# Kernel tuning notes

Measured on AMD Instinct MI355X. Metric: run time of the kernel, lower is better.

Reference implementation:

```python
"""Hybrid chunk-causal streaming-encoder trunk, DEPTH consecutive residual layers.

Inputs : x (BATCH, SEQ, D_MODEL) float32 plus all learned parameters (per-layer stacks).
Output : (BATCH, SEQ, D_MODEL), the residual stream after DEPTH layers, with the meta tokens dropped.

The 16 learned meta tokens are prepended, so the working length is L = N_META + SEQ.
Even layers: pre-RMSNorm -> ONE combined input projection whose columns are split between
  [RG-LRU recurrent branch | RG-LRU GeLU gate | FoX q | FoX k | FoX v | FoX forget logits].
  The head-group outputs are concatenated and passed through ONE output projection. Then pre-RMSNorm -> SwiGLU.
Odd layers : pre-RMSNorm -> multi-scale retention (chunkwise-recurrent form, chunk-causal), then pre-RMSNorm -> SwiGLU.
"""
import jax, jax.numpy as jnp
from jax import lax

D_MODEL = 4096
BATCH = 4
SEQ = 4096
DEPTH = 2

CHUNK = 64
N_META = 16
Q_BLOCK = 128
RMS_EPS = 1e-6

LRU_WIDTH = D_MODEL // 2
LRU_BLOCKS = 16
LRU_BLOCK_DIM = LRU_WIDTH // LRU_BLOCKS
CONV_WIDTH = 4
LRU_C = 8.0
FOX_HEADS = 16
FOX_HEAD_DIM = (D_MODEL // 2) // FOX_HEADS
FOX_WIDTH = FOX_HEADS * FOX_HEAD_DIM
AB_IN = 2 * LRU_WIDTH + 3 * FOX_WIDTH + FOX_HEADS
AB_MIX = LRU_WIDTH + FOX_WIDTH

RET_HEADS = 16
RET_QK_DIM = D_MODEL // RET_HEADS
RET_V_DIM = 2 * D_MODEL // RET_HEADS
RET_QK_WIDTH = RET_HEADS * RET_QK_DIM
RET_V_WIDTH = RET_HEADS * RET_V_DIM
RET_IN = 2 * RET_QK_WIDTH + 2 * RET_V_WIDTH
ROPE_BASE = 10000.0

D_FF = -(-8 * D_MODEL // (3 * 256)) * 256

N_EVEN = (DEPTH + 1) // 2
N_ODD = DEPTH // 2


def rms_norm(x, g):
    xf = x.astype(jnp.float32)
    y = xf * lax.rsqrt(jnp.mean(xf * xf, axis=-1, keepdims=True) + RMS_EPS)
    return (y * g.astype(jnp.float32)).astype(x.dtype)


def swiglu(x, w_gate, w_up, w_down):
    return (jax.nn.silu(x @ w_gate) * (x @ w_up)) @ w_down


def causal_depthwise_conv(x, w, b):
    L = x.shape[1]
    K = w.shape[0]
    xp = jnp.pad(x, ((0, 0), (K - 1, 0), (0, 0)))
    y = b
    for j in range(K):
        y = y + xp[:, j:j + L] * w[j]
    return y


def rg_lru(x, w_a, b_a, w_x, b_x, lam):
    Bsz, L, C = x.shape
    xb = x.reshape(Bsz, L, LRU_BLOCKS, LRU_BLOCK_DIM)
    r = jax.nn.sigmoid(jnp.einsum('blnc,ncd->blnd', xb, w_a).reshape(Bsz, L, C) + b_a)
    i = jax.nn.sigmoid(jnp.einsum('blnc,ncd->blnd', xb, w_x).reshape(Bsz, L, C) + b_x)
    log_a = -LRU_C * jax.nn.softplus(-lam.astype(jnp.float32)) * r.astype(jnp.float32)
    a = jnp.exp(log_a)
    gated_x = jnp.sqrt(-jnp.expm1(2.0 * log_a)) * (i * x).astype(jnp.float32)

    def combine(p, q):
        a1, b1 = p
        a2, b2 = q
        return a1 * a2, a2 * b1 + b2

    _, h = lax.associative_scan(combine, (a, gated_x), axis=1)
    return h.astype(x.dtype)


def forgetting_attention(q, k, v, f_logit):
    Bsz, L, H, Dh = q.shape
    log_f = jax.nn.log_sigmoid(f_logit.astype(jnp.float32))
    cum = jnp.cumsum(log_f, axis=1).transpose(0, 2, 1)
    n_blocks = -(-L // Q_BLOCK)
    pad = n_blocks * Q_BLOCK - L
    qp = jnp.pad(q, ((0, 0), (0, pad), (0, 0), (0, 0)))
    cq = jnp.pad(cum, ((0, 0), (0, 0), (0, pad)))
    scale = Dh ** -0.5
    key_pos = jnp.arange(L)

    def block(i):
        start = i * Q_BLOCK
        qb = lax.dynamic_slice_in_dim(qp, start, Q_BLOCK, axis=1)
        cb = lax.dynamic_slice_in_dim(cq, start, Q_BLOCK, axis=2)
        s = jnp.einsum('bqhd,bkhd->bhqk', qb, k).astype(jnp.float32) * scale
        s = s + cb[..., None] - cum[:, :, None, :]
        qpos = start + jnp.arange(Q_BLOCK)
        s = jnp.where(key_pos[None, :] <= qpos[:, None], s, -jnp.inf)
        p = jax.nn.softmax(s, axis=-1).astype(v.dtype)
        return jnp.einsum('bhqk,bkhd->bqhd', p, v)

    out = lax.map(block, jnp.arange(n_blocks))
    out = out.transpose(1, 0, 2, 3, 4).reshape(Bsz, n_blocks * Q_BLOCK, H, Dh)
    return out[:, :L]


def lru_fox_mixer(h, w_in, b_f, conv_w, conv_b, w_a, b_a, w_x, b_x, lam, q_norm, k_norm, w_out):
    Bsz, L, _ = h.shape
    z = h @ w_in
    cuts = [LRU_WIDTH, 2 * LRU_WIDTH, 2 * LRU_WIDTH + FOX_WIDTH,
            2 * LRU_WIDTH + 2 * FOX_WIDTH, 2 * LRU_WIDTH + 3 * FOX_WIDTH]
    x_lru, gate, q, k, v, f = jnp.split(z, cuts, axis=-1)
    x_lru = causal_depthwise_conv(x_lru, conv_w, conv_b)
    y_lru = rg_lru(x_lru, w_a, b_a, w_x, b_x, lam) * jax.nn.gelu(gate)
    q = rms_norm(q.reshape(Bsz, L, FOX_HEADS, FOX_HEAD_DIM), q_norm)
    k = rms_norm(k.reshape(Bsz, L, FOX_HEADS, FOX_HEAD_DIM), k_norm)
    v = v.reshape(Bsz, L, FOX_HEADS, FOX_HEAD_DIM)
    y_fox = forgetting_attention(q, k, v, f + b_f).reshape(Bsz, L, FOX_WIDTH)
    return jnp.concatenate([y_lru, y_fox.astype(y_lru.dtype)], axis=-1) @ w_out


def rotary(x, pos):
    half = x.shape[-1] // 2
    inv = ROPE_BASE ** (-jnp.arange(half, dtype=jnp.float32) / half)
    ang = pos[:, None].astype(jnp.float32) * inv[None, :]
    cos = jnp.cos(ang)[None, :, None, :]
    sin = jnp.sin(ang)[None, :, None, :]
    xf = x.astype(jnp.float32)
    x1, x2 = xf[..., :half], xf[..., half:]
    return jnp.concatenate([x1 * cos - x2 * sin, x1 * sin + x2 * cos], axis=-1).astype(x.dtype)


def retention_mixer(h, w_in, ret_norm, w_out):
    Bsz, L, _ = h.shape
    z = h @ w_in
    q, k, v, g = jnp.split(z, [RET_QK_WIDTH, 2 * RET_QK_WIDTH, 2 * RET_QK_WIDTH + RET_V_WIDTH], axis=-1)
    pos = jnp.arange(L)
    q = rotary(q.reshape(Bsz, L, RET_HEADS, RET_QK_DIM), pos)
    k = rotary(k.reshape(Bsz, L, RET_HEADS, RET_QK_DIM), pos) * (RET_QK_DIM ** -0.5)
    v = v.reshape(Bsz, L, RET_HEADS, RET_V_DIM)
    lead = (-N_META) % CHUNK
    padw = ((0, 0), (lead, 0), (0, 0), (0, 0))
    Lp = L + lead
    n_chunks = Lp // CHUNK

    def to_chunks(t):
        return jnp.pad(t, padw).reshape(Bsz, n_chunks, CHUNK, RET_HEADS, -1).transpose(1, 0, 3, 2, 4)

    qc, kc, vc = to_chunks(q), to_chunks(k), to_chunks(v)
    log_gamma = jnp.log(1.0 - 2.0 ** (-5.0 - jnp.arange(RET_HEADS, dtype=jnp.float32)))
    idx = jnp.arange(CHUNK, dtype=jnp.float32)
    intra_decay = jnp.exp(log_gamma[:, None, None] * jnp.abs(idx[:, None] - idx[None, :]))
    q_decay = jnp.exp(log_gamma[:, None] * (idx + 1.0))[..., None]
    k_decay = jnp.exp(log_gamma[:, None] * (CHUNK - 1.0 - idx))[..., None]
    chunk_decay = jnp.exp(log_gamma * CHUNK)[:, None, None]

    def step(S, inp):
        qb, kb, vb = inp
        s = jnp.einsum('bhcd,bhmd->bhcm', qb, kb) * intra_decay
        o = jnp.einsum('bhcm,bhme->bhce', s, vb) + jnp.einsum('bhcd,bhde->bhce', qb * q_decay, S)
        S = S * chunk_decay + jnp.einsum('bhmd,bhme->bhde', kb * k_decay, vb)
        return S, o

    S0 = jnp.zeros((Bsz, RET_HEADS, RET_QK_DIM, RET_V_DIM), jnp.float32)
    _, o = lax.scan(step, S0, (qc, kc, vc))
    o = o.transpose(1, 0, 3, 2, 4).reshape(Bsz, Lp, RET_HEADS, RET_V_DIM)[:, lead:]
    o = rms_norm(o, ret_norm.reshape(RET_HEADS, RET_V_DIM)).reshape(Bsz, L, RET_V_WIDTH).astype(h.dtype)
    return (jax.nn.silu(g) * o) @ w_out


def setup_inputs(seed: int = 0) -> dict:
    key = jax.random.key(seed)
    ks = jax.random.split(key, 24)
    f32 = jnp.float32

    def nrm(k, shape, fan_in):
        return jax.random.normal(k, shape, f32) * (fan_in ** -0.5)

    def gain(k, shape):
        return 1.0 + 0.01 * jax.random.normal(k, shape, f32)

    def small(k, shape):
        return 0.01 * jax.random.normal(k, shape, f32)

    a0 = jax.random.uniform(ks[11], (N_EVEN, LRU_WIDTH), f32, 0.9, 0.999)
    p = a0 ** (1.0 / LRU_C)
    lam = jnp.log(p) - jnp.log1p(-p)
    return {
        "x": jax.random.normal(ks[0], (BATCH, SEQ, D_MODEL), f32),
        "meta_tokens": jax.random.normal(ks[1], (N_META, D_MODEL), f32),
        "ab_norm": gain(ks[2], (N_EVEN, D_MODEL)),
        "ab_w_in": nrm(ks[3], (N_EVEN, D_MODEL, AB_IN), D_MODEL),
        "ab_b_f": 2.0 + 0.1 * jax.random.normal(ks[4], (N_EVEN, FOX_HEADS), f32),
        "ab_conv_w": nrm(ks[5], (N_EVEN, CONV_WIDTH, LRU_WIDTH), CONV_WIDTH),
        "ab_conv_b": small(ks[6], (N_EVEN, LRU_WIDTH)),
        "ab_w_a": nrm(ks[7], (N_EVEN, LRU_BLOCKS, LRU_BLOCK_DIM, LRU_BLOCK_DIM), LRU_BLOCK_DIM),
        "ab_b_a": small(ks[8], (N_EVEN, LRU_WIDTH)),
        "ab_w_x": nrm(ks[9], (N_EVEN, LRU_BLOCKS, LRU_BLOCK_DIM, LRU_BLOCK_DIM), LRU_BLOCK_DIM),
        "ab_b_x": small(ks[10], (N_EVEN, LRU_WIDTH)),
        "ab_lambda": lam,
        "ab_q_norm": gain(ks[12], (N_EVEN, FOX_HEAD_DIM)),
        "ab_k_norm": gain(ks[13], (N_EVEN, FOX_HEAD_DIM)),
        "ab_w_out": nrm(ks[14], (N_EVEN, AB_MIX, D_MODEL), AB_MIX),
        "c_norm": gain(ks[15], (N_ODD, D_MODEL)),
        "c_w_in": nrm(ks[16], (N_ODD, D_MODEL, RET_IN), D_MODEL),
        "c_ret_norm": gain(ks[17], (N_ODD, RET_V_WIDTH)),
        "c_w_out": nrm(ks[18], (N_ODD, RET_V_WIDTH, D_MODEL), RET_V_WIDTH),
        "ffn_norm": gain(ks[19], (DEPTH, D_MODEL)),
        "ffn_w_gate": nrm(ks[20], (DEPTH, D_MODEL, D_FF), D_MODEL),
        "ffn_w_up": nrm(ks[21], (DEPTH, D_MODEL, D_FF), D_MODEL),
        "ffn_w_down": nrm(ks[22], (DEPTH, D_FF, D_MODEL), D_FF),
    }


def reference(x, meta_tokens, ab_norm, ab_w_in, ab_b_f, ab_conv_w, ab_conv_b, ab_w_a, ab_b_a,
              ab_w_x, ab_b_x, ab_lambda, ab_q_norm, ab_k_norm, ab_w_out, c_norm, c_w_in,
              c_ret_norm, c_w_out, ffn_norm, ffn_w_gate, ffn_w_up, ffn_w_down):
    Bsz = x.shape[0]
    meta = jnp.broadcast_to(meta_tokens[None].astype(x.dtype), (Bsz, N_META, D_MODEL))
    h = jnp.concatenate([meta, x], axis=1)
    for layer in range(DEPTH):
        j = layer // 2
        if layer % 2 == 0:
            h = h + lru_fox_mixer(rms_norm(h, ab_norm[j]), ab_w_in[j], ab_b_f[j], ab_conv_w[j],
                                  ab_conv_b[j], ab_w_a[j], ab_b_a[j], ab_w_x[j], ab_b_x[j],
                                  ab_lambda[j], ab_q_norm[j], ab_k_norm[j], ab_w_out[j])
        else:
            h = h + retention_mixer(rms_norm(h, c_norm[j]), c_w_in[j], c_ret_norm[j], c_w_out[j])
        h = h + swiglu(rms_norm(h, ffn_norm[layer]), ffn_w_gate[layer], ffn_w_up[layer], ffn_w_down[layer])
    return h[:, N_META:]
```

## Files before the change

kernel.hip:

```cpp
#include <hip/hip_runtime.h>
#include <cstdio>
#include <cstdint>
#ifndef MK_PER_PHASE
#define MK_PER_PHASE 0
#endif
constexpr int DM = 4096, NB = 4, SEQ = 4096, NMETA = 16, LSEQ = NMETA + SEQ;
constexpr int MTOK = NB * SEQ;
constexpr int MMETA = MTOK;
constexpr int MP = 65 * 256;
constexpr int LRU_W = 2048, FOX_H = 16, FOX_D = 128, AB_IN = 10256, AB_Z = 10240;
constexpr int RET_H = 16, RET_QK = 256, RET_V = 512, RET_IN = 24576, RET_VW = 8192;
constexpr int DFF = 11008;
constexpr float RMS_EPS = 1e-6f;
namespace pg8 {
#define PG8_LAS __attribute__((address_space(3)))
typedef unsigned short bf16_t;
typedef short bf16x8 __attribute__((ext_vector_type(8)));
typedef float f32x4 __attribute__((ext_vector_type(4)));
typedef unsigned u32x4 __attribute__((ext_vector_type(4)));
constexpr int BM = 256, BK = 64, HALF = 128, HTB = HALF * BK * 2  , STAGE_BYTES = 8 * HTB, NXCD = 8, WGM = 8;

__host__ __device__ __forceinline__ int lds_byte(int r, int c) { const int st = (r >> 4) * 2 + (c >> 5), rr = r & 15, cc = c & 31, ob = rr * 64 + cc * 2; return st * 1024 + (ob ^ (((ob >> 9) & 1) << 5)); }
__host__ __device__ __forceinline__ void stage_rc(int b, int& R, int& C) { const int st = b / 1024, sb = b % 1024, swz = sb ^ (((sb >> 9) & 1) << 5); R = (st >> 1) * 16 + swz / 64; C = (st & 1) * 32 + (swz % 64) / 2; }
__host__ __device__ __forceinline__ int perm32(int rho) { const int n = rho >> 4, i = rho & 15; return 8 * (i >> 2) + 4 * n + (i & 3); }

struct Unit { int pm, pn, kb, kn; };
struct Gemm { const bf16_t* A; const bf16_t* Bt; int M, N, K; };

struct StaticOrder {
    int nM, nN, nwg, G, c, ntk;
    __host__ __device__ void init(int M, int N, int K, int G_, int c_) { nM = M / BM; nN = N / BM; nwg = nM * nN; G = G_; c = c_; ntk = K / BK; }
    __host__ __device__ bool next(int i, Unit& u) const {
        const long L = (long)i * G + c; if (L >= nwg) return false;
        int wgid = (int)L; { const int q = nwg / NXCD, r = nwg % NXCD, xcd = wgid % NXCD, off = wgid / NXCD; wgid = (xcd < r ? xcd * (q + 1) : r * (q + 1) + (xcd - r) * q) + off; }
        const int nig = WGM * nN, gid = wgid / nig, fm = gid * WGM, gsz = (nM - fm) < WGM ? (nM - fm) : WGM;
        u.pm = fm + ((wgid % nig) % gsz); u.pn = (wgid % nig) / gsz; u.kb = 0; u.kn = ntk; return true;
    }
    __device__ __forceinline__ void a_ready(const Unit&) const {}
    __device__ __forceinline__ void done(const Unit&) const {}
};

struct SplitMetaOrder : StaticOrder {
    int nreg, nsplit; unsigned* ticket; volatile PG8_LAS unsigned* flag;
    __device__ void init2(int N, int K, int G_, int c_, unsigned* ticket_, volatile PG8_LAS unsigned* flag_) { init(64 * BM, N, K, G_, c_); nreg = nwg; nsplit = 16; ticket = ticket_; flag = flag_; }
    __device__ bool next(int i, Unit& u) const {
        const long L = (long)i * G + c;
        if (L < nreg) return StaticOrder::next(i, u);
        const int x = (int)(L - nreg); if (x >= nsplit * nN) return false;
        const int s = x % nsplit; u.pm = 64; u.pn = x / nsplit;
        const int base = (ntk / 2) / nsplit, rem = (ntk / 2) % nsplit;
        u.kb = 2 * (s * base + (s < rem ? s : rem)); u.kn = 2 * (base + (s < rem ? 1 : 0)); return true;
    }
    __device__ __forceinline__ void a_ready(const Unit&) const {}
    __device__ __forceinline__ void done(const Unit& u) const {
        if (u.pm == 64) { asm volatile("s_waitcnt vmcnt(0)" ::: "memory");
            if ((threadIdx.x & 63) == 0) { const unsigned old = __hip_atomic_fetch_add(ticket, 1u, __ATOMIC_RELAXED, __HIP_MEMORY_SCOPE_AGENT); if (old + 1u == (unsigned)(nsplit * nN * 8)) flag[0] = 1u; } }
    }
};
__device__ __forceinline__ unsigned cvt_pk_bf16(float lo, float hi) { unsigned r; asm volatile("v_cvt_pk_bf16_f32 %0, %1, %2" : "=v"(r) : "v"(lo), "v"(hi)); return r; }
__device__ __forceinline__ u32x4 pack8(const f32x4 a, const f32x4 b) { u32x4 w; w.x = cvt_pk_bf16(a[0], a[1]); w.y = cvt_pk_bf16(a[2], a[3]); w.z = cvt_pk_bf16(b[0], b[1]); w.w = cvt_pk_bf16(b[2], b[3]); return w; }
__device__ __forceinline__ float row_rstd(const float* ssq, int r) { return 1.0f / sqrtf(ssq[r] * (1.0f / 4096.0f) + RMS_EPS); }

struct EpiIn0 {
    static constexpr bool PERM = true, AFTER_DRAIN = false;
    bf16_t* Z; float* F; const float* ssq;
    __device__ __forceinline__ void operator()(const f32x4 (&acc)[2][2][4][2], const Unit& u, int wr, int wc, int fr, int fq) const {
        const int row0 = u.pm * BM + wr * 64 + fr;
        if (u.pn < 40) {
            const int col0 = u.pn * BM + wc * 32 + 8 * fq;
#pragma unroll
            for (int ai = 0; ai < 2; ++ai)
#pragma unroll
                for (int m = 0; m < 4; ++m) { const int r = row0 + ai * HALF + m * 16; const float rs = row_rstd(ssq, r); bf16_t* rowp = Z + (size_t)r * AB_Z + col0;
#pragma unroll
                    for (int bj = 0; bj < 2; ++bj) *(u32x4*)(rowp + bj * HALF) = pack8(acc[ai][bj][m][0] * rs, acc[ai][bj][m][1] * rs); }
        } else if (wc == 0 && fq < 2) {
#pragma unroll
            for (int ai = 0; ai < 2; ++ai)
#pragma unroll
                for (int m = 0; m < 4; ++m) { const int r = row0 + ai * HALF + m * 16; const float rs = row_rstd(ssq, r); float* fp = F + (size_t)r * 16 + 8 * fq;
                    *(f32x4*)(fp) = acc[ai][0][m][0] * rs; *(f32x4*)(fp + 4) = acc[ai][0][m][1] * rs; }
        }
    }
};
struct EpiRes {
    static constexpr bool PERM = true, AFTER_DRAIN = false;
    float* Htok; float* Hmeta; bf16_t* XB; float* ssq_out; int K_TILES; const float* gnext;
    __device__ __forceinline__ void operator()(const f32x4 (&acc)[2][2][4][2], const Unit& u, int wr, int wc, int fr, int fq) const {
        const int row0 = u.pm * BM + wr * 64 + fr, col0 = u.pn * BM + wc * 32 + 8 * fq;
        if (u.pm == MTOK / BM && u.kn != K_TILES) {
            if (wr == 0) {
#pragma unroll
                for (int m = 0; m < 4; ++m) { float* hp = Hmeta + (size_t)(m * 16 + fr) * DM + col0;
#pragma unroll
                    for (int bj = 0; bj < 2; ++bj)
#pragma unroll
                        for (int n = 0; n < 2; ++n)
#pragma unroll
                            for (int j = 0; j < 4; ++j) atomicAdd(hp + bj * HALF + 4 * n + j, acc[0][bj][m][n][j]); } }
            return; }
        float* H = u.pm < MTOK / BM ? Htok : Hmeta - (size_t)MTOK * DM;
        f32x4 gn[2][2];
#pragma unroll
        for (int bj = 0; bj < 2; ++bj) { gn[bj][0] = *(const f32x4*)(gnext + col0 + bj * HALF); gn[bj][1] = *(const f32x4*)(gnext + col0 + bj * HALF + 4); }
#pragma unroll
        for (int ai = 0; ai < 2; ++ai)
#pragma unroll
            for (int m = 0; m < 4; ++m) { const int r = row0 + ai * HALF + m * 16; float* hp = H + (size_t)r * DM + col0; bf16_t* xp = XB + (size_t)r * DM + col0; float s = 0.f;
#pragma unroll
                for (int bj = 0; bj < 2; ++bj) { const f32x4 v0 = *(const f32x4*)(hp + bj * HALF) + acc[ai][bj][m][0], v1 = *(const f32x4*)(hp + bj * HALF + 4) + acc[ai][bj][m][1];
                    *(f32x4*)(hp + bj * HALF) = v0; *(f32x4*)(hp + bj * HALF + 4) = v1; *(u32x4*)(xp + bj * HALF) = pack8(v0 * gn[bj][0], v1 * gn[bj][1]);
                    s += (v0[0] * v0[0] + v0[1] * v0[1]) + (v0[2] * v0[2] + v0[3] * v0[3]) + (v1[0] * v1[0] + v1[1] * v1[1]) + (v1[2] * v1[2] + v1[3] * v1[3]); }
                s += __shfl_xor(s, 16); s += __shfl_xor(s, 32);
                if (fq == 0) atomicAdd(ssq_out + r, s);
                asm volatile("" ::: "memory"); }
    }
};
struct EpiFinal {
    static constexpr bool PERM = true, AFTER_DRAIN = false;
    float* OUT;
    __device__ __forceinline__ void operator()(const f32x4 (&acc)[2][2][4][2], const Unit& u, int wr, int wc, int fr, int fq) const {
        const int row0 = u.pm * BM + wr * 64 + fr, col0 = u.pn * BM + wc * 32 + 8 * fq;
#pragma unroll
        for (int ai = 0; ai < 2; ++ai)
#pragma unroll
            for (int m = 0; m < 4; ++m) { const int r = row0 + ai * HALF + m * 16; float* op = OUT + (size_t)r * DM + col0; const float* hp = op;
#pragma unroll
                for (int bj = 0; bj < 2; ++bj) { const f32x4 v0 = *(const f32x4*)(hp + bj * HALF) + acc[ai][bj][m][0], v1 = *(const f32x4*)(hp + bj * HALF + 4) + acc[ai][bj][m][1];
                    *(f32x4*)(op + bj * HALF) = v0; *(f32x4*)(op + bj * HALF + 4) = v1; }
                asm volatile("" ::: "memory"); }
    }
};
struct EpiGU {
    static constexpr bool PERM = true, AFTER_DRAIN = false;
    bf16_t* HID; const float* ssq;
    __device__ __forceinline__ void operator()(const f32x4 (&acc)[2][2][4][2], const Unit& u, int wr, int wc, int fr, int fq) const {
        const int row0 = u.pm * BM + wr * 64 + fr, col0 = u.pn * HALF + wc * 32 + 8 * fq;
#pragma unroll
        for (int ai = 0; ai < 2; ++ai)
#pragma unroll
            for (int m = 0; m < 4; ++m) { const int r = row0 + ai * HALF + m * 16; const float rs = row_rstd(ssq, r); f32x4 o[2];
#pragma unroll
                for (int n = 0; n < 2; ++n)
#pragma unroll
                    for (int j = 0; j < 4; ++j) { const float g = acc[ai][0][m][n][j] * rs, uu = acc[ai][1][m][n][j] * rs;
                        o[n][j] = g * uu * __builtin_amdgcn_rcpf(1.0f + __expf(-g)); }
                *(u32x4*)(HID + (size_t)r * DFF + col0) = pack8(o[0], o[1]); }
    }
};
struct EpiIn1 {
    static constexpr bool PERM = true, AFTER_DRAIN = false;
    bf16_t* Z; const float* ssq;
    __device__ __forceinline__ void operator()(const f32x4 (&acc)[2][2][4][2], const Unit& u, int wr, int wc, int fr, int fq) const {
        const int row0 = u.pm * BM + wr * 64 + fr, col0 = u.pn * BM + wc * 32 + 8 * fq;
        if (u.pn < 32) {
            const float sc = u.pn < 16 ? 1.0f : 0.0625f;
            float inv[2][4];
#pragma unroll
            for (int n = 0; n < 2; ++n)
#pragma unroll
                for (int j = 0; j < 4; ++j) inv[n][j] = exp2f(-(float)(wc * 32 + 8 * fq + 4 * n + j) * (13.287712379549449f / 128.0f));
#pragma unroll
            for (int ai = 0; ai < 2; ++ai)
#pragma unroll
                for (int m = 0; m < 4; ++m) { const int r = row0 + ai * HALF + m * 16; const float rs = row_rstd(ssq, r) * sc;
                    const float t = (float)(r < MTOK ? NMETA + (r & (SEQ - 1)) : ((r - MTOK) & 15));
                    f32x4 o1[2], o2[2];
#pragma unroll
                    for (int n = 0; n < 2; ++n)
#pragma unroll
                        for (int j = 0; j < 4; ++j) { const float x1 = acc[ai][0][m][n][j] * rs, x2 = acc[ai][1][m][n][j] * rs;
                            const float ang = t * inv[n][j]; float rev = ang * 0.15915494309189535f; rev = rev - floorf(rev);
                            const float c = __builtin_amdgcn_cosf(rev), s = __builtin_amdgcn_sinf(rev);
                            o1[n][j] = x1 * c - x2 * s; o2[n][j] = x1 * s + x2 * c; }
                    bf16_t* rowp = Z + (size_t)r * RET_IN + col0;
                    *(u32x4*)(rowp) = pack8(o1[0], o1[1]); *(u32x4*)(rowp + HALF) = pack8(o2[0], o2[1]); }
        } else {
#pragma unroll
            for (int ai = 0; ai < 2; ++ai)
#pragma unroll
                for (int m = 0; m < 4; ++m) { const int r = row0 + ai * HALF + m * 16; const float rs = row_rstd(ssq, r); bf16_t* rowp = Z + (size_t)r * RET_IN + col0;
#pragma unroll
                    for (int bj = 0; bj < 2; ++bj) *(u32x4*)(rowp + bj * HALF) = pack8(acc[ai][bj][m][0] * rs, acc[ai][bj][m][1] * rs); }
        }
    }
};

template <class Epi, class Sched, bool ALIGN_EPI = false, bool SP2 = false>
__device__ __forceinline__ void gemm_phase(PG8_LAS unsigned char* lds, const Gemm g, const Sched& S, const Epi& E) {
    const int tid = threadIdx.x, wid = __builtin_amdgcn_readfirstlane(tid >> 6), lane = tid & 63, wr = wid >> 2, wc = wid & 3, fr = lane & 15, fq = lane >> 4;
    const int K = g.K; int nt;
    unsigned voffA[2], voffB[2];
#pragma unroll
    for (int i = 0; i < 2; ++i) { int R, C; stage_rc(tid * 16 + i * 8192, R, C); const int Rb = Epi::PERM ? ((R & ~31) + perm32(R & 31)) : R;
        voffA[i] = (unsigned)(R * K + C) * 2u; voffB[i] = (unsigned)(Rb * K + C) * 2u; }
    const size_t kstep = (size_t)(BK * 2);
    const size_t hstep = (size_t)HALF * K * 2;
    const size_t tstep = 2 * hstep;
// ... 153 lines not shown

#define XB_TMO      128
#define XB_XCNT(j)  (256  + 64 * (j))
#define XB_XSUB(j)  (1280 + 64 * (j))
#define XB_XGEN(j)  (2304 + 64 * (j))
#define XB_TOP      3328
#define XB_TOPGEN   3392
#define XCD_BAR_WORDS 3456
#define XB_SPIN_CAP (1u << 22)

__device__ __forceinline__ unsigned xb_ld(unsigned* p)              { return __hip_atomic_load(p, __ATOMIC_RELAXED, __HIP_MEMORY_SCOPE_AGENT); }
__device__ __forceinline__ unsigned xb_add(unsigned* p, unsigned v) { return __hip_atomic_fetch_add(p, v, __ATOMIC_RELAXED, __HIP_MEMORY_SCOPE_AGENT); }
__device__ __forceinline__ unsigned xb_xcc_id() { return (unsigned)__builtin_amdgcn_s_getreg((3 << 11) | 20) & 0xFu; }
#define XB_SPIN(cond, bar) do { unsigned _sp = 0; while (cond) { __builtin_amdgcn_s_sleep(1); \
    if ((++_sp & 255u) == 0u) { if (xb_ld(&(bar)[XB_TMO])) break; if (_sp > XB_SPIN_CAP) { atomicAdd(&(bar)[XB_TMO], 1u); break; } } } } while (0)

struct XcdBarrier {
    unsigned* bar; unsigned x;
    volatile LAS unsigned* st;
};
__device__ __forceinline__ XcdBarrier xcd_barrier_post(unsigned* bar, volatile LAS unsigned* st) {
    XcdBarrier b; b.bar = bar; b.x = xb_xcc_id(); b.st = st;
    if (threadIdx.x == 0) (void)xb_add(&bar[XB_XCNT(b.x)], 1u);
    return b;
}
__device__ __forceinline__ void xcd_barrier_complete(unsigned* bar, unsigned x, unsigned& nloc, unsigned& nx) {
    const unsigned G = gridDim.x * gridDim.y * gridDim.z;
    unsigned sum, cnt, mine, sp = 0u;
    for (;;) {
        sum = 0u; cnt = 0u; mine = 0u;
#pragma unroll
        for (unsigned j = 0; j < 16; ++j) { const unsigned c = xb_ld(&bar[XB_XCNT(j)]); sum += c; cnt += (c > 0u) ? 1u : 0u; mine = (j == x) ? c : mine; }
        if (sum == G) break;
        __builtin_amdgcn_s_sleep(1);
        if ((++sp & 255u) == 0u) { if (xb_ld(&bar[XB_TMO])) break; if (sp > XB_SPIN_CAP) { atomicAdd(&bar[XB_TMO], 1u); break; } }
    }
    nloc = mine > 0u ? mine : 1u; nx = cnt > 0u ? cnt : 1u;
}
__device__ __forceinline__ void xcd_barrier(const XcdBarrier& b) {
    asm volatile("s_waitcnt vmcnt(0)" ::: "memory");
    __syncthreads();
    if (threadIdx.x == 0) {
        unsigned* bar = b.bar;
        __builtin_amdgcn_s_waitcnt(0);
        unsigned nloc = b.st[0], nx = b.st[1];
        if (nloc == 0u) { xcd_barrier_complete(bar, b.x, nloc, nx); b.st[0] = nloc; b.st[1] = nx; }
        const unsigned old = xb_add(&bar[XB_XSUB(b.x)], 1u);
        const unsigned gen = old / nloc;
        if (old + 1u == (gen + 1u) * nloc) {
            __builtin_amdgcn_fence(__ATOMIC_RELEASE, "agent");
            asm volatile("s_waitcnt vmcnt(0)" ::: "memory");
            const unsigned og = xb_add(&bar[XB_TOP], 1u);
            const unsigned tg = og / nx;
            if (og + 1u == (tg + 1u) * nx) xb_add(&bar[XB_TOPGEN], 1u);
            else XB_SPIN(xb_ld(&bar[XB_TOPGEN]) == tg, bar);
            __builtin_amdgcn_fence(__ATOMIC_ACQUIRE, "agent");
            xb_add(&bar[XB_XGEN(b.x)], 1u);
            asm volatile("s_waitcnt vmcnt(0)" ::: "memory");
        } else {
            XB_SPIN(xb_ld(&bar[XB_XGEN(b.x)]) == gen, bar);
            __builtin_amdgcn_fence(__ATOMIC_ACQUIRE, "agent");
            asm volatile("s_waitcnt vmcnt(0)" ::: "memory");
        }
    }
    __syncthreads();
}

struct Args { const float* in[23]; float* out; unsigned char* ws; int ph_lo, ph_hi; };
__device__ __forceinline__ float* h_row(float* out, unsigned char* ws, int r) { return r < MTOK ? out + (size_t)r * DM : (float*)(ws + WS_HMETA) + (size_t)(r - MTOK) * DM; }
struct Frame {
    LAS unsigned char* lds;
    volatile LAS unsigned* MISC;
    unsigned char* ws;
    int tid, lane, wave, G;
};
__device__ __forceinline__ float wave_sum(float v) {
#pragma unroll
    for (int o = 1; o < 64; o <<= 1) v += __shfl_xor(v, o);
    return v;
}

template <int MODE, int KCH>
__device__ __forceinline__ void p0_tr(const float* W, int K, int N, bf16* WT, LAS unsigned* tile, int item, int lane) {
    const int nnb = (N + 63) / 64, kc = item / nnb, nb = item - kc * nnb, k0 = kc * KCH, n0 = nb * 64;
    const int kq = lane >> 4, nq = lane & 15; const int n = n0 + 4 * nq; const bool ok = n < N;
    const float* src = W + (size_t)(k0 + 2 * kq) * N + (ok ? n : 0);
    const int nr = lane >> 3, kch = lane & 7;
    f32x4 va[8][2], vb[8][2];
#define P0_LOAD(v, sub) do { _Pragma("unroll") for (int i = 0; i < 8; ++i) { const float* p_ = src + (size_t)(64 * (sub) + 8 * i) * N; v[i][0] = *(const GAS f32x4*)p_; v[i][1] = *(const GAS f32x4*)(p_ + N); } } while (0)
#define P0_PROC(v, sub) do { const int kb = k0 + 64 * (sub); \
        _Pragma("unroll") for (int i = 0; i < 8; ++i) { \
            _Pragma("unroll") for (int c = 0; c < 4; ++c) tile[(4 * nq + c) * 33 + 4 * i + kq] = pk2(v[i][0][c], v[i][1][c]); } \
        LDS_WAIT(); asm volatile("" ::: "memory"); \
        _Pragma("unroll") for (int st = 0; st < 8; ++st) { const int row = 8 * st + nr; const LAS unsigned* tp = tile + row * 33 + 4 * kch; \
            v4u o; o.x = tp[0]; o.y = tp[1]; o.z = tp[2]; o.w = tp[3]; \
            const int ng = n0 + row; const int drow = MODE == 0 ? ng : (MODE == 1 ? 256 * (ng >> 7) + (ng & 127) : 256 * (ng >> 7) + 128 + (ng & 127)); \
            if (ng < N) *(GAS v4u*)(WT + (size_t)drow * K + kb + 8 * kch) = o; } \
        LDS_WAIT(); asm volatile("" ::: "memory"); } while (0)
    P0_LOAD(va, 0);
#pragma unroll 1
    for (int sub = 0; sub < KCH / 64; sub += 2) {
        P0_LOAD(vb, sub + 1);
        P0_PROC(va, sub);
        if (sub + 2 < KCH / 64) P0_LOAD(va, sub + 2);
        P0_PROC(vb, sub + 1);
    }
#undef P0_LOAD
#undef P0_PROC
}
__device__ __forceinline__ void p0_row(Frame& F, const float* x, const float* meta, const float* gain, float* out, int r) {
    float* hrow = h_row(out, F.ws, r); bf16* xrow = (bf16*)(F.ws + WS_XB) + (size_t)r * DM;
    const float* src = r < MTOK ? x + (size_t)r * DM : meta + (size_t)((r - MTOK) & 15) * DM;
    const bool pad = r >= MTOK + NB * NMETA;
    float s = 0.f;
#pragma unroll 4
    for (int j = 0; j < 16; ++j) { const int e = (F.lane + 64 * j) * 4;
        f32x4 v = pad ? (f32x4){0.f, 0.f, 0.f, 0.f} : *(const GAS f32x4*)(src + e);
        s += (v.x * v.x + v.y * v.y) + (v.z * v.z + v.w * v.w);
        *(GAS f32x4*)(hrow + e) = v; const f32x4 gn = *(const GAS f32x4*)(gain + e); v2u w; w.x = pk2(v.x * gn.x, v.y * gn.y); w.y = pk2(v.z * gn.z, v.w * gn.w); *(GAS v2u*)(xrow + e) = w; }
    s = wave_sum(s);
    if (F.lane == 0) ((float*)(F.ws + WS_SSQ0))[r] = s;
}
#ifndef CONV_IN_P2
#define CONV_IN_P2 1
#endif
constexpr int P0_KC = 256;
constexpr int CV_G = 172 * (DM / P0_KC), CV_D = 64 * (DFF / P0_KC), CV_IN1 = 384 * (DM / P0_KC), CV_O1 = 64 * (RET_VW / P0_KC);
constexpr int CV_FINE = 2 * (2 * CV_G + CV_D) + CV_IN1 + CV_O1;
constexpr int CV_PER = 32, N_CONV = CONV_IN_P2 ? (CV_FINE + CV_PER - 1) / CV_PER : 0;
struct ConvPtrs { const float *wg, *wu, *wd, *win1, *wo1, *fnorm, *cnorm; };
__device__ __forceinline__ void conv_fine_b2(unsigned char* ws, LAS unsigned* tile, const ConvPtrs P, int it, int lane) {
    int r = it;
    if (r < CV_G) { p0_tr<1, P0_KC>(P.wg, DM, DFF, (bf16*)(ws + WS_WGU0), tile, r, lane); return; } r -= CV_G;
    if (r < CV_G) { p0_tr<2, P0_KC>(P.wu, DM, DFF, (bf16*)(ws + WS_WGU0), tile, r, lane); return; } r -= CV_G;
    if (r < CV_D) { p0_tr<0, P0_KC>(P.wd, DFF, DM, (bf16*)(ws + WS_WD0), tile, r, lane); return; } r -= CV_D;
    if (r < CV_IN1) { p0_tr<0, P0_KC>(P.win1, DM, RET_IN, (bf16*)(ws + WS_WIN1), tile, r, lane); return; } r -= CV_IN1;
    if (r < CV_O1) { p0_tr<0, P0_KC>(P.wo1, RET_VW, DM, (bf16*)(ws + WS_WOUT1), tile, r, lane); return; } r -= CV_O1;
    if (r < CV_G) { p0_tr<1, P0_KC>(P.wg + (size_t)DM * DFF, DM, DFF, (bf16*)(ws + WS_WGU1), tile, r, lane); return; } r -= CV_G;
    if (r < CV_G) { p0_tr<2, P0_KC>(P.wu + (size_t)DM * DFF, DM, DFF, (bf16*)(ws + WS_WGU1), tile, r, lane); return; } r -= CV_G;
    p0_tr<0, P0_KC>(P.wd + (size_t)DFF * DM, DFF, DM, (bf16*)(ws + WS_WD1), tile, r, lane);
}
__device__ __forceinline__ void conv_item(unsigned char* ws, LAS unsigned char* ldsb, ConvPtrs P, int ci, int wave, int lane) {
    LAS unsigned* tile = (LAS unsigned*)(ldsb + wave * 8448);
    for (int k = wave; k < CV_PER; k += NWAVES) { const int it = __builtin_amdgcn_readfirstlane(ci * CV_PER + k); if (it < CV_FINE) conv_fine_b2(ws, tile, P, it, lane); }
}
__device__ __forceinline__ void p0_prologue(Frame& F, const Args& A) {
    const int gw = __builtin_amdgcn_readfirstlane(blockIdx.x * NWAVES + F.wave), NGW = F.G * NWAVES;
    unsigned char* ws = F.ws;
    constexpr int KC = P0_KC; LAS unsigned* tile = (LAS unsigned*)(F.lds + F.wave * 8448);
    constexpr int I_IN0 = 161 * (DM / KC), I_SQ = 64 * (DM / KC), I_BD = 16 * 2;
    constexpr int NITEMS = I_IN0 + I_SQ + 2 * I_BD;
    for (int it = gw; it < NITEMS; it += NGW) {
        int r = it;
        if (r < I_IN0) { p0_tr<0, KC>(A.in[3], DM, AB_IN, (bf16*)(ws + WS_WIN0), tile, r, F.lane); continue; } r -= I_IN0;
        if (r < I_SQ) { p0_tr<0, KC>(A.in[14], DM, DM, (bf16*)(ws + WS_WOUT0), tile, r, F.lane); continue; } r -= I_SQ;
        if (r < I_BD) { const int blk = r >> 1; p0_tr<0, 128>(A.in[7] + (size_t)blk * 16384, 128, 128, (bf16*)(ws + WS_WAT) + (size_t)blk * 16384, tile, r & 1, F.lane); continue; } r -= I_BD;
        { const int blk = r >> 1; p0_tr<0, 128>(A.in[9] + (size_t)blk * 16384, 128, 128, (bf16*)(ws + WS_WXT) + (size_t)blk * 16384, tile, r & 1, F.lane); }
    }
#if !CONV_IN_P2
    { const ConvPtrs CP{A.in[20], A.in[21], A.in[22], A.in[16], A.in[18], A.in[19], A.in[15]};
      for (int it = gw; it < CV_FINE; it += NGW) conv_fine_b2(ws, tile, CP, it, F.lane); }
#endif
    for (int m = gw; m < MP; m += NGW) p0_row(F, A.in[0], A.in[1], A.in[2], A.out, m);
}

__device__ __forceinline__ float sigmoidf_fast(float x) { return __builtin_amdgcn_rcpf(1.0f + __expf(-x)); }
__device__ __forceinline__ float gelu_tanh(float g) { const float z = 0.7978845608028654f * (g + 0.044715f * g * g * g); const float e = __expf(2.0f * z); return 0.5f * g * (2.0f - 2.0f * __builtin_amdgcn_rcpf(e + 1.0f)); }

constexpr int LRU_XA = 0, LRU_STRIDE = 272, LRU_XF = 17408, LRU_XF_STRIDE = 132  , LRU_GT = 51200, LRU_YT = 68608;
__device__ __forceinline__ void lru_item(Frame& F, const Args& A, int b, int n) {
    const bf16* z0 = (const bf16*)(F.ws + WS_Z); bf16* y0 = (bf16*)(F.ws + WS_Y0);
    const int tid = F.tid, lane = F.lane, w = F.wave, fr = lane & 15, fq = lane >> 4;
    LAS unsigned char* lds = F.lds;
    LAS float* XF = (LAS float*)(lds + LRU_XF);
    const int c8 = (tid & 15) * 8, r4 = tid >> 4;
    const int ch0 = n * 128 + c8;
    float cw[4][8], cb[8];
#pragma unroll
    for (int e = 0; e < 8; ++e) { cb[e] = A.in[6][ch0 + e];
#pragma unroll
        for (int j = 0; j < 4; ++j) cw[j][e] = A.in[5][j * LRU_W + ch0 + e]; }
    const int dch = n * 128 + 16 * w + fr;
    const float ba = A.in[8][dch], bx = A.in[10][dch];
    const float cneg = -8.0f * log1pf(expf(-A.in[11][dch]));
    bf16x8 bwa[4], bwx[4];
    { const bf16* wat = (const bf16*)(F.ws + WS_WAT) + ((size_t)n * 128 + 16 * w + fr) * 128 + 8 * fq; const bf16* wxt = (const bf16*)(F.ws + WS_WXT) + ((size_t)n * 128 + 16 * w + fr) * 128 + 8 * fq;
#pragma unroll
      for (int ks = 0; ks < 4; ++ks) { bwa[ks] = *(const bf16x8*)(wat + 32 * ks); bwx[ks] = *(const bf16x8*)(wxt + 32 * ks); } }
    float hc = 0.f;
    v4u xr[2][4], gv[2];
#define LRU_LOAD(tau) do { _Pragma("unroll") for (int q = 0; q < 2; ++q) { const int t = 64 * (tau) + r4 + 32 * q - 48; \
            gv[q] = (v4u){0u, 0u, 0u, 0u}; if (t >= 0) gv[q] = *(const GAS v4u*)(z0 + (size_t)row_of(b, t) * AB_Z + LRU_W + ch0); \
            _Pragma("unroll") for (int j = 0; j < 4; ++j) { const int tj = t - 3 + j; xr[q][j] = (v4u){0u, 0u, 0u, 0u}; if (tj >= 0) xr[q][j] = *(const GAS v4u*)(z0 + (size_t)row_of(b, tj) * AB_Z + ch0); } } } while (0)
    LRU_LOAD(0);
    for (int tau = 0; tau < 65; ++tau) {
#pragma unroll
        for (int q = 0; q < 2; ++q) {
            const int rr = r4 + 32 * q;
            float xc[8];
#pragma unroll
            for (int e = 0; e < 8; ++e) xc[e] = cb[e];
#pragma unroll
// ... 359 lines not shown
#undef RT_PREFETCH
    __syncthreads();
}
__device__ __forceinline__ void p7_retention(Frame& F, const Args& A, bool accum) {
    for (int item = blockIdx.x; item < NB * RET_H * 4; item += F.G) ret_item(F, A, item >> 6, (item >> 2) & 15, item & 3, accum);
}
__device__ __forceinline__ void p8_gate(Frame& F, const Args& A) {
    const bf16* z1 = (const bf16*)(F.ws + WS_Z); bf16* ob = (bf16*)(F.ws + WS_Y1); const float* ssqo = (const float*)(F.ws + WS_SSQO); const float* gain = A.in[17];
    const int gt = blockIdx.x * NTHREADS + F.tid, nthr = F.G * NTHREADS;
    const int c = (gt & 1023) * 8, hd = c >> 9, rstep = nthr >> 10, r0 = (gt >> 10) < rstep ? (gt >> 10) : MTOK;
    const f32x4 g0 = *(const GAS f32x4*)(gain + c), g1 = *(const GAS f32x4*)(gain + c + 4);
    for (int r = r0; r < MTOK; r += 4 * rstep) {
        v4u gw[4], ow[4]; float ss[4];
#pragma unroll
        for (int k = 0; k < 4; ++k) { const int rr = r + k * rstep; if (rr < MTOK) { gw[k] = *(const GAS v4u*)(z1 + (size_t)rr * RET_IN + 16384 + c); ow[k] = *(const GAS v4u*)(ob + (size_t)rr * RET_VW + c); ss[k] = ssqo[(size_t)rr * 16 + hd]; } }
#pragma unroll
        for (int k = 0; k < 4; ++k) { const int rr = r + k * rstep; if (rr < MTOK) {
            const float rs = 1.0f / sqrtf(ss[k] * (1.0f / 512.0f) + RMS_EPS);
            float gf[8], of[8], y[8]; unpack8(gw[k], gf); unpack8(ow[k], of);
#pragma unroll
            for (int e = 0; e < 8; ++e) { const float gn = e < 4 ? g0[e] : g1[e - 4]; y[e] = gf[e] * sigmoidf_fast(gf[e]) * (of[e] * rs * gn); }
            *(GAS v4u*)(ob + (size_t)rr * RET_VW + c) = pack8f(y); } }
    }
}


__device__ __forceinline__ void meta_fixup(Frame& F, const float* Hmeta, bf16* XB, float* ssq, const float* gain) {
    __syncthreads();
    if (F.MISC[4] != 0u) {
        __builtin_amdgcn_fence(__ATOMIC_ACQUIRE, "agent"); asm volatile("s_waitcnt vmcnt(0)" ::: "memory");
        for (int row = F.wave; row < NB * NMETA; row += NWAVES) { const float* hrow = Hmeta + (size_t)row * DM; bf16* xrow = XB + (size_t)(MTOK + row) * DM; float s = 0.f;
#pragma unroll 4
            for (int j = 0; j < 16; ++j) { const int e = (F.lane + 64 * j) * 4; const f32x4 v = *(const GAS f32x4*)(hrow + e);
                s += (v.x * v.x + v.y * v.y) + (v.z * v.z + v.w * v.w); const f32x4 gn = *(const GAS f32x4*)(gain + e); v2u w; w.x = pk2(v.x * gn.x, v.y * gn.y); w.y = pk2(v.z * gn.z, v.w * gn.w); *(GAS v2u*)(xrow + e) = w; }
            s = wave_sum(s);
            if (F.lane == 0) ssq[MTOK + row] = s; }
        __syncthreads();
        if (F.tid == 0) F.MISC[4] = 0u;
    }
    __syncthreads();
}

__global__ void __launch_bounds__(NTHREADS, 2) hybrid_fwd(Args args) {
    extern __shared__ __attribute__((aligned(16))) unsigned char lds_raw[];
    Frame F;
    F.lds = (LAS unsigned char*)lds_raw;
    F.MISC = (volatile LAS unsigned*)(F.lds + MISC_OFF);
    F.tid = threadIdx.x; F.lane = F.tid & 63; F.wave = __builtin_amdgcn_readfirstlane(F.tid >> 6);
    F.G = gridDim.x; F.ws = args.ws;
    if (F.tid < 64) F.MISC[F.tid] = 0u;
    __syncthreads();
    unsigned* ctl = (unsigned*)(F.ws + WS_CTL);
#if !MK_PER_PHASE
    const XcdBarrier bar = xcd_barrier_post(ctl + CW_BAR, F.MISC + 8);
#define GRID_BAR() xcd_barrier(bar)
#else
#define GRID_BAR() do { } while (0)
#endif
    const int lo = args.ph_lo, hi = args.ph_hi;
#ifndef PHASE_MASK
#define PHASE_MASK 0xFFF
#endif
#define IN(k) ((((PHASE_MASK) >> (k)) & 1) && lo <= (k) && (k) < hi)
#define BOTH(k) (IN(k) && IN((k) + 1))
#ifndef REPEAT_MASK
#define REPEAT_MASK 0
#endif
#define REPS(k) (1 + (((REPEAT_MASK) >> (k)) & 1))
    unsigned char* ws = F.ws;
    bf16* XB = (bf16*)(ws + WS_XB); float* Htok = args.out; float* Hmeta = (float*)(ws + WS_HMETA); bf16* Z = (bf16*)(ws + WS_Z); bf16* Y0 = (bf16*)(ws + WS_Y0); bf16* Y1 = (bf16*)(ws + WS_Y1);
    float* SSQ0 = (float*)(ws + WS_SSQ0); float* SSQ1 = (float*)(ws + WS_SSQ1); float* SSQ2 = (float*)(ws + WS_SSQ2); float* SSQ3 = (float*)(ws + WS_SSQ3);
    const int c = (int)blockIdx.x;

    if (IN(0)) { p0_prologue(F, args); if (REPS(0) > 1) p0_prologue(F, args); if (BOTH(0)) GRID_BAR(); }
    if (IN(1)) {
        pg8::Gemm g{XB, (const bf16*)(ws + WS_WIN0), MP, 41 * 256, DM}; pg8::StaticOrder S; S.init(MP, 41 * 256, DM, F.G, c);
        pg8::EpiIn0 E{Z, (float*)(ws + WS_FBUF), SSQ0};
        pg8::gemm_phase<pg8::EpiIn0, pg8::StaticOrder, true, true>(F.lds, g, S, E); if (REPS(1) > 1) { pg8::gemm_phase<pg8::EpiIn0, pg8::StaticOrder, true, true>(F.lds, g, S, E); }
        if (BOTH(1)) GRID_BAR();
    }
    if (IN(2)) { p2_mixer0(F, args, 0); if (REPS(2) > 1) { GRID_BAR(); p2_mixer0(F, args, 1); } if (BOTH(2)) GRID_BAR(); }
    if (IN(3)) {
        pg8::Gemm g{Y0, (const bf16*)(ws + WS_WOUT0), MP, DM, DM}; pg8::SplitMetaOrder S; S.init2(DM, DM, F.G, c, ctl + CW_TK3, F.MISC + 4);
        pg8::EpiRes E{Htok, Hmeta, XB, SSQ1, DM / 64, args.in[19]};
        pg8::gemm_phase<pg8::EpiRes, pg8::SplitMetaOrder, true, true>(F.lds, g, S, E);
        meta_fixup(F, Hmeta, XB, SSQ1, args.in[19]);
        if (BOTH(3)) GRID_BAR();
    }
    if (IN(4)) {
        pg8::Gemm g{XB, (const bf16*)(ws + WS_WGU0), MP, 2 * DFF, DM}; pg8::StaticOrder S; S.init(MP, 2 * DFF, DM, F.G, c);
        pg8::EpiGU E{Z, SSQ1};
        pg8::gemm_phase<pg8::EpiGU, pg8::StaticOrder, true, true>(F.lds, g, S, E); if (REPS(4) > 1) { pg8::gemm_phase<pg8::EpiGU, pg8::StaticOrder, true, true>(F.lds, g, S, E); }
        if (BOTH(4)) GRID_BAR();
    }
    if (IN(5)) {
        pg8::Gemm g{Z, (const bf16*)(ws + WS_WD0), MP, DM, DFF}; pg8::SplitMetaOrder S; S.init2(DM, DFF, F.G, c, ctl + CW_TK5, F.MISC + 4);
        pg8::EpiRes E{Htok, Hmeta, XB, SSQ2, DFF / 64, args.in[15]};
        pg8::gemm_phase<pg8::EpiRes, pg8::SplitMetaOrder, true, true>(F.lds, g, S, E);
        meta_fixup(F, Hmeta, XB, SSQ2, args.in[15]);
        if (BOTH(5)) GRID_BAR();
    }
    if (IN(6)) {
        pg8::Gemm g{XB, (const bf16*)(ws + WS_WIN1), MP, RET_IN, DM}; pg8::StaticOrder S; S.init(MP, RET_IN, DM, F.G, c);
        pg8::EpiIn1 E{Z, SSQ2};
        pg8::gemm_phase<pg8::EpiIn1, pg8::StaticOrder, true, true>(F.lds, g, S, E); if (REPS(6) > 1) { pg8::gemm_phase<pg8::EpiIn1, pg8::StaticOrder, true, true>(F.lds, g, S, E); }
        if (BOTH(6)) GRID_BAR();
    }
    if (IN(7)) { p7_retention(F, args, true); if (REPS(7) > 1) p7_retention(F, args, false); if (BOTH(7)) GRID_BAR(); }
    if (IN(8)) { p8_gate(F, args); if (BOTH(8)) GRID_BAR(); }
    if (IN(9)) {
        pg8::Gemm g{Y1, (const bf16*)(ws + WS_WOUT1), MTOK, DM, RET_VW}; pg8::StaticOrder S; S.init(MTOK, DM, RET_VW, F.G, c);
        pg8::EpiRes E{Htok, Hmeta, XB, SSQ3, RET_VW / 64, args.in[19] + DM};
        pg8::gemm_phase<pg8::EpiRes, pg8::StaticOrder, true, true>(F.lds, g, S, E);
        if (BOTH(9)) GRID_BAR();
    }
    if (IN(10)) {
        pg8::Gemm g{XB, (const bf16*)(ws + WS_WGU1), MTOK, 2 * DFF, DM}; pg8::StaticOrder S; S.init(MTOK, 2 * DFF, DM, F.G, c);
        pg8::EpiGU E{Z, SSQ3};
        pg8::gemm_phase<pg8::EpiGU, pg8::StaticOrder, true, true>(F.lds, g, S, E); if (REPS(10) > 1) { pg8::gemm_phase<pg8::EpiGU, pg8::StaticOrder, true, true>(F.lds, g, S, E); }
        if (BOTH(10)) GRID_BAR();
    }
    if (IN(11)) {
        pg8::Gemm g{Z, (const bf16*)(ws + WS_WD1), MTOK, DM, DFF}; pg8::StaticOrder S; S.init(MTOK, DM, DFF, F.G, c);
        pg8::EpiFinal E{args.out};
        pg8::gemm_phase<pg8::EpiFinal, pg8::StaticOrder, true, true>(F.lds, g, S, E);
    }
#undef IN
#undef BOTH
}

extern "C" void kernel_launch(void* const* d_in, const int* in_sizes, int n_in, void* d_out, int out_size, void* d_ws, size_t ws_size, hipStream_t stream) {
    static int grid = 0;
    if (grid == 0) {
        if (n_in != 23 || in_sizes[0] != MTOK * DM || out_size != MTOK * DM || ws_size < WS_END) { fprintf(stderr, "kernel_launch: unexpected shapes (n_in %d, in0 %d, out %d, ws %zu < %zu); nothing launched\n", n_in, n_in > 0 ? in_sizes[0] : -1, out_size, ws_size, (size_t)WS_END); grid = -1; return; }
        int dev = 0, cus = 0, per_cu = 0;
        if (hipGetDevice(&dev) != hipSuccess || hipDeviceGetAttribute(&cus, hipDeviceAttributeMultiprocessorCount, dev) != hipSuccess) { fprintf(stderr, "kernel_launch: device query failed\n"); grid = -1; return; }
        if (hipFuncSetAttribute((const void*)hybrid_fwd, hipFuncAttributeMaxDynamicSharedMemorySize, LDS_BYTES) != hipSuccess) { fprintf(stderr, "kernel_launch: hipFuncSetAttribute failed\n"); grid = -1; return; }
        if (hipOccupancyMaxActiveBlocksPerMultiprocessor(&per_cu, (const void*)hybrid_fwd, NTHREADS, LDS_BYTES) != hipSuccess || per_cu < 1) { fprintf(stderr, "kernel_launch: occupancy query reports %d workgroups per CU\n", per_cu); }
        (void)hipGetLastError();
        grid = cus;
    }
    if (grid < 0) return;
    if (hipMemsetAsync((char*)d_ws + WS_CTL, 0, CTL_ZERO_BYTES, stream) != hipSuccess) { fprintf(stderr, "kernel_launch: memset failed\n"); return; }
    Args a{};
    for (int i = 0; i < 23; ++i) a.in[i] = (const float*)d_in[i];
    a.out = (float*)d_out; a.ws = (unsigned char*)d_ws;
#if MK_PER_PHASE
    for (int p = 0; p < NPHASES; ++p) { a.ph_lo = p; a.ph_hi = p + 1; hipLaunchKernelGGL(hybrid_fwd, dim3(grid), dim3(NTHREADS), LDS_BYTES, stream, a); }
#else
    a.ph_lo = 0; a.ph_hi = NPHASES;
    hipLaunchKernelGGL(hybrid_fwd, dim3(grid), dim3(NTHREADS), LDS_BYTES, stream, a);
#endif
    const hipError_t le = hipPeekAtLastError();
    if (le != hipSuccess) fprintf(stderr, "kernel_launch: launch failed: %s\n", hipGetErrorName(le));
}
```

Measured before the change: 14.05 ms.

## Read residual from input directly, drop prologue copy, stream weight transpose

The prologue no longer copies the token rows of x into the residual buffer; instead the first residual epilogue reads x directly as its input and writes the sum to the output buffer. The weight-transpose prologue changes its work-item ordering to walk K-chunks within an N-block, drops the double-buffered register prefetch, and uses nontemporal loads and stores. These target the extra full-activation write and cache pollution from the one-shot weight transpose, at the risk of less latency hiding in the transpose loop. The compiler memory barrier in the residual epilogue is also relaxed to every other row group.

```diff
diff --git a/kernel.hip b/kernel.hip
--- a/kernel.hip
+++ b/kernel.hip
@@ -85,7 +85,7 @@
 };
 struct EpiRes {
     static constexpr bool PERM = true, AFTER_DRAIN = false;
-    float* Htok; float* Hmeta; bf16_t* XB; float* ssq_out; int K_TILES; const float* gnext;
+    const float* Hin; float* Htok; float* Hmeta; bf16_t* XB; float* ssq_out; int K_TILES; const float* gnext;
     __device__ __forceinline__ void operator()(const f32x4 (&acc)[2][2][4][2], const Unit& u, int wr, int wc, int fr, int fq) const {
         const int row0 = u.pm * BM + wr * 64 + fr, col0 = u.pn * BM + wc * 32 + 8 * fq;
         if (u.pm == MTOK / BM && u.kn != K_TILES) {
@@ -100,20 +100,21 @@
                             for (int j = 0; j < 4; ++j) atomicAdd(hp + bj * HALF + 4 * n + j, acc[0][bj][m][n][j]); } }
             return; }
         float* H = u.pm < MTOK / BM ? Htok : Hmeta - (size_t)MTOK * DM;
+        const float* HI = u.pm < MTOK / BM ? Hin : Hmeta - (size_t)MTOK * DM;
         f32x4 gn[2][2];
 #pragma unroll
         for (int bj = 0; bj < 2; ++bj) { gn[bj][0] = *(const f32x4*)(gnext + col0 + bj * HALF); gn[bj][1] = *(const f32x4*)(gnext + col0 + bj * HALF + 4); }
 #pragma unroll
         for (int ai = 0; ai < 2; ++ai)
 #pragma unroll
-            for (int m = 0; m < 4; ++m) { const int r = row0 + ai * HALF + m * 16; float* hp = H + (size_t)r * DM + col0; bf16_t* xp = XB + (size_t)r * DM + col0; float s = 0.f;
-#pragma unroll
-                for (int bj = 0; bj < 2; ++bj) { const f32x4 v0 = *(const f32x4*)(hp + bj * HALF) + acc[ai][bj][m][0], v1 = *(const f32x4*)(hp + bj * HALF + 4) + acc[ai][bj][m][1];
+            for (int m = 0; m < 4; ++m) { const int r = row0 + ai * HALF + m * 16; float* hp = H + (size_t)r * DM + col0; const float* hi = HI + (size_t)r * DM + col0; bf16_t* xp = XB + (size_t)r * DM + col0; float s = 0.f;
+#pragma unroll
+                for (int bj = 0; bj < 2; ++bj) { const f32x4 v0 = *(const f32x4*)(hi + bj * HALF) + acc[ai][bj][m][0], v1 = *(const f32x4*)(hi + bj * HALF + 4) + acc[ai][bj][m][1];
                     *(f32x4*)(hp + bj * HALF) = v0; *(f32x4*)(hp + bj * HALF + 4) = v1; *(u32x4*)(xp + bj * HALF) = pack8(v0 * gn[bj][0], v1 * gn[bj][1]);
                     s += (v0[0] * v0[0] + v0[1] * v0[1]) + (v0[2] * v0[2] + v0[3] * v0[3]) + (v1[0] * v1[0] + v1[1] * v1[1]) + (v1[2] * v1[2] + v1[3] * v1[3]); }
                 s += __shfl_xor(s, 16); s += __shfl_xor(s, 32);
                 if (fq == 0) atomicAdd(ssq_out + r, s);
-                asm volatile("" ::: "memory"); }
+                if (m & 1) asm volatile("" ::: "memory"); }
     }
 };
 struct EpiFinal {
@@ -433,12 +434,12 @@
 
 template <int MODE, int KCH>
 __device__ __forceinline__ void p0_tr(const float* W, int K, int N, bf16* WT, LAS unsigned* tile, int item, int lane) {
-    const int nnb = (N + 63) / 64, kc = item / nnb, nb = item - kc * nnb, k0 = kc * KCH, n0 = nb * 64;
+    const int nkc = K / KCH, nb = item / nkc, kc = item - nb * nkc, k0 = kc * KCH, n0 = nb * 64;
     const int kq = lane >> 4, nq = lane & 15; const int n = n0 + 4 * nq; const bool ok = n < N;
     const float* src = W + (size_t)(k0 + 2 * kq) * N + (ok ? n : 0);
     const int nr = lane >> 3, kch = lane & 7;
-    f32x4 va[8][2], vb[8][2];
-#define P0_LOAD(v, sub) do { _Pragma("unroll") for (int i = 0; i < 8; ++i) { const float* p_ = src + (size_t)(64 * (sub) + 8 * i) * N; v[i][0] = *(const GAS f32x4*)p_; v[i][1] = *(const GAS f32x4*)(p_ + N); } } while (0)
+    f32x4 va[8][2];
+#define P0_LOAD(v, sub) do { _Pragma("unroll") for (int i = 0; i < 8; ++i) { const float* p_ = src + (size_t)(64 * (sub) + 8 * i) * N; v[i][0] = __builtin_nontemporal_load((const GAS f32x4*)p_); v[i][1] = __builtin_nontemporal_load((const GAS f32x4*)(p_ + N)); } } while (0)
 #define P0_PROC(v, sub) do { const int kb = k0 + 64 * (sub); \
         _Pragma("unroll") for (int i = 0; i < 8; ++i) { \
             _Pragma("unroll") for (int c = 0; c < 4; ++c) tile[(4 * nq + c) * 33 + 4 * i + kq] = pk2(v[i][0][c], v[i][1][c]); } \
@@ -446,16 +447,10 @@
         _Pragma("unroll") for (int st = 0; st < 8; ++st) { const int row = 8 * st + nr; const LAS unsigned* tp = tile + row * 33 + 4 * kch; \
             v4u o; o.x = tp[0]; o.y = tp[1]; o.z = tp[2]; o.w = tp[3]; \
             const int ng = n0 + row; const int drow = MODE == 0 ? ng : (MODE == 1 ? 256 * (ng >> 7) + (ng & 127) : 256 * (ng >> 7) + 128 + (ng & 127)); \
-            if (ng < N) *(GAS v4u*)(WT + (size_t)drow * K + kb + 8 * kch) = o; } \
+            if (ng < N) __builtin_nontemporal_store(o, (GAS v4u*)(WT + (size_t)drow * K + kb + 8 * kch)); } \
         LDS_WAIT(); asm volatile("" ::: "memory"); } while (0)
-    P0_LOAD(va, 0);
 #pragma unroll 1
-    for (int sub = 0; sub < KCH / 64; sub += 2) {
-        P0_LOAD(vb, sub + 1);
-        P0_PROC(va, sub);
-        if (sub + 2 < KCH / 64) P0_LOAD(va, sub + 2);
-        P0_PROC(vb, sub + 1);
-    }
+    for (int sub = 0; sub < KCH / 64; ++sub) { P0_LOAD(va, sub); P0_PROC(va, sub); }
 #undef P0_LOAD
 #undef P0_PROC
 }
@@ -468,7 +463,8 @@
     for (int j = 0; j < 16; ++j) { const int e = (F.lane + 64 * j) * 4;
         f32x4 v = pad ? (f32x4){0.f, 0.f, 0.f, 0.f} : *(const GAS f32x4*)(src + e);
         s += (v.x * v.x + v.y * v.y) + (v.z * v.z + v.w * v.w);
-        *(GAS f32x4*)(hrow + e) = v; const f32x4 gn = *(const GAS f32x4*)(gain + e); v2u w; w.x = pk2(v.x * gn.x, v.y * gn.y); w.y = pk2(v.z * gn.z, v.w * gn.w); *(GAS v2u*)(xrow + e) = w; }
+        if (r >= MTOK) *(GAS f32x4*)(hrow + e) = v;
+        const f32x4 gn = *(const GAS f32x4*)(gain + e); v2u w; w.x = pk2(v.x * gn.x, v.y * gn.y); w.y = pk2(v.z * gn.z, v.w * gn.w); *(GAS v2u*)(xrow + e) = w; }
     s = wave_sum(s);
     if (F.lane == 0) ((float*)(F.ws + WS_SSQ0))[r] = s;
 }
@@ -994,7 +990,7 @@
     if (IN(2)) { p2_mixer0(F, args, 0); if (REPS(2) > 1) { GRID_BAR(); p2_mixer0(F, args, 1); } if (BOTH(2)) GRID_BAR(); }
     if (IN(3)) {
         pg8::Gemm g{Y0, (const bf16*)(ws + WS_WOUT0), MP, DM, DM}; pg8::SplitMetaOrder S; S.init2(DM, DM, F.G, c, ctl + CW_TK3, F.MISC + 4);
-        pg8::EpiRes E{Htok, Hmeta, XB, SSQ1, DM / 64, args.in[19]};
+        pg8::EpiRes E{args.in[0], Htok, Hmeta, XB, SSQ1, DM / 64, args.in[19]};
         pg8::gemm_phase<pg8::EpiRes, pg8::SplitMetaOrder, true, true>(F.lds, g, S, E);
         meta_fixup(F, Hmeta, XB, SSQ1, args.in[19]);
         if (BOTH(3)) GRID_BAR();
@@ -1007,7 +1003,7 @@
     }
     if (IN(5)) {
         pg8::Gemm g{Z, (const bf16*)(ws + WS_WD0), MP, DM, DFF}; pg8::SplitMetaOrder S; S.init2(DM, DFF, F.G, c, ctl + CW_TK5, F.MISC + 4);
-        pg8::EpiRes E{Htok, Hmeta, XB, SSQ2, DFF / 64, args.in[15]};
+        pg8::EpiRes E{Htok, Htok, Hmeta, XB, SSQ2, DFF / 64, args.in[15]};
         pg8::gemm_phase<pg8::EpiRes, pg8::SplitMetaOrder, true, true>(F.lds, g, S, E);
         meta_fixup(F, Hmeta, XB, SSQ2, args.in[15]);
         if (BOTH(5)) GRID_BAR();
@@ -1022,7 +1018,7 @@
     if (IN(8)) { p8_gate(F, args); if (BOTH(8)) GRID_BAR(); }
     if (IN(9)) {
         pg8::Gemm g{Y1, (const bf16*)(ws + WS_WOUT1), MTOK, DM, RET_VW}; pg8::StaticOrder S; S.init(MTOK, DM, RET_VW, F.G, c);
-        pg8::EpiRes E{Htok, Hmeta, XB, SSQ3, RET_VW / 64, args.in[19] + DM};
+        pg8::EpiRes E{Htok, Htok, Hmeta, XB, SSQ3, RET_VW / 64, args.in[19] + DM};
         pg8::gemm_phase<pg8::EpiRes, pg8::StaticOrder, true, true>(F.lds, g, S, E);
         if (BOTH(9)) GRID_BAR();
     }
```

After: 13.94 ms. About the same (-0.8%).
